# Optimization experiments

Measured on AMD Instinct MI355X. Metric: run time of the kernel, lower is better.

Reference implementation:

```python
import math
import jax
import jax.numpy as jnp
from jax import lax

D_MODEL = 2048
BATCH = 4
SEQ = 2048
DEPTH = 1
DEC_BATCH = 128
DEC_SEQ = 4
PAST_LEN = 2048
PAGE_SIZE = 128

N_HEADS = 16
N_KV_HEADS = 4
D_HEAD = 64
ATTN_W = N_HEADS * D_HEAD
KV_W = N_KV_HEADS * D_HEAD
IDX_HEADS = 8
D_IDX = 64
TOPK_MAX = 256
Q_BLOCK = 128
S5_W = D_MODEL // 2
S5_GROUP = 16
S5_GROUPS = S5_W // S5_GROUP
S5_STATE = 64
STEP_MIN = 0.001
STEP_MAX = 0.1
D_FF = 11 * D_MODEL // 4
CONV_W = 3
EPS = 1e-6
IN_SPLITS = (ATTN_W, KV_W, KV_W, IDX_HEADS * D_IDX, D_IDX, IDX_HEADS, S5_W, D_MODEL, D_MODEL)
IN_COLS = sum(IN_SPLITS)


def _rmsnorm(x, g):
    xf = x.astype(jnp.float32)
    y = xf * lax.rsqrt(jnp.mean(xf * xf, axis=-1, keepdims=True) + EPS) * g.astype(jnp.float32)
    return y.astype(x.dtype)


def _dsa_block(q, qi, wi, qpos, k, v, ki, kpos):
    b, t = q.shape[0], q.shape[1]
    k_sel = min(TOPK_MAX, k.shape[1] // 4)
    logits = jax.nn.relu(jnp.einsum('bthd,bsd->btsh', qi.astype(jnp.float32), ki.astype(jnp.float32)) * (D_IDX ** -0.5))
    score = jnp.einsum('btsh,bth->bts', logits, wi.astype(jnp.float32) * (IDX_HEADS ** -0.5))
    causal = kpos[None, :] <= qpos[:, None]
    score = jnp.where(causal[None], score, -jnp.inf)
    _, idx = lax.top_k(score, k_sel)
    valid = kpos[idx] <= qpos[None, :, None]
    gather = jax.vmap(lambda rows, ii: rows[ii])
    k_g = gather(k, idx).astype(jnp.float32)
    v_g = gather(v, idx).astype(jnp.float32)
    qg = q.reshape(b, t, N_KV_HEADS, N_HEADS // N_KV_HEADS, D_HEAD).astype(jnp.float32)
    s = jnp.einsum('btngd,btjnd->btngj', qg, k_g) * (D_HEAD ** -0.5)
    s = jnp.where(valid[:, :, None, None, :], s, -jnp.inf)
    p = jax.nn.softmax(s, axis=-1)
    o = jnp.einsum('btngj,btjnd->btngd', p, v_g)
    return o.reshape(b, t, ATTN_W).astype(q.dtype)


def _dsa_attend(q, qi, wi, qpos, k, v, ki, kpos):
    b, t = q.shape[0], q.shape[1]
    if t > Q_BLOCK and t % Q_BLOCK == 0:
        nb = t // Q_BLOCK

        def blocks(a):
            return jnp.moveaxis(a.reshape(b, nb, Q_BLOCK, *a.shape[2:]), 1, 0)

        out = lax.map(lambda args: _dsa_block(*args, k, v, ki, kpos),
                      (blocks(q), blocks(qi), blocks(wi), qpos.reshape(nb, Q_BLOCK)))
        return jnp.moveaxis(out, 0, 1).reshape(b, t, ATTN_W)
    return _dsa_block(q, qi, wi, qpos, k, v, ki, kpos)


def _lin_combine(left, right):
    a1, b1 = left
    a2, b2 = right
    return a2 * a1, a2 * b1 + b2


def _s5(u, x0_re, x0_im, a_re, a_im, log_step, b_re, b_im, c_re, c_im, d_skip):
    b, t = u.shape[0], u.shape[1]
    f32 = jnp.float32
    uf = u.astype(f32).reshape(b, t, S5_GROUPS, S5_GROUP)
    lam = lax.complex(a_re.astype(f32), a_im.astype(f32))
    step = jnp.exp(log_step.astype(f32))[:, None]
    lam_bar = jnp.exp(lam * step)
    b_bar = ((lam_bar - 1.0) / lam)[..., None] * lax.complex(b_re.astype(f32), b_im.astype(f32))
    bu = jnp.einsum('gpc,btgc->btgp', b_bar, uf.astype(jnp.complex64))
    x0 = lax.complex(x0_re.astype(f32), x0_im.astype(f32))
    bu = bu.at[:, 0].add(lam_bar[None] * x0)
    decay = jnp.broadcast_to(lam_bar, bu.shape)
    _, xs = lax.associative_scan(_lin_combine, (decay, bu), axis=1)
    c = lax.complex(c_re.astype(f32), c_im.astype(f32))
    y = jnp.real(jnp.einsum('gcp,btgp->btgc', c, xs)) + d_skip.astype(f32).reshape(S5_GROUPS, S5_GROUP) * uf
    last = xs[:, -1]
    return y.reshape(b, t, S5_W), jnp.real(last), jnp.imag(last)


def _conv_ffn(h, conv_state, w_up, conv_w, conv_b, w_down):
    t = h.shape[1]
    up = h @ w_up
    padded = jnp.concatenate([conv_state.astype(up.dtype), up], axis=1)
    mixed = conv_b
    for j in range(CONV_W):
        mixed = mixed + conv_w[j] * padded[:, j:j + t]
    gate, val = jnp.split(mixed, 2, axis=-1)
    out = (jax.nn.silu(gate) * val) @ w_down
    return out, padded[:, t:]


def _split_points():
    pts, acc = [], 0
    for w in IN_SPLITS[:-1]:
        acc += w
        pts.append(acc)
    return pts


def _layer(x, k_past, v_past, ki_past, s_re, s_im, conv_state, lp):
    (norm_mix, w_in, w_attn_proj, a_re, a_im, log_step, b_re, b_im, c_re, c_im, d_skip,
     w_glu, w_out, norm_ffn, w_up, conv_w, conv_b, w_down) = lp
    b, t = x.shape[0], x.shape[1]
    h = _rmsnorm(x, norm_mix)
    proj = h @ w_in
    q, k, v, qi, ki, wi, u, ga, gb = jnp.split(proj, _split_points(), axis=-1)
    q = q.reshape(b, t, N_HEADS, D_HEAD)
    k = k.reshape(b, t, N_KV_HEADS, D_HEAD)
    v = v.reshape(b, t, N_KV_HEADS, D_HEAD)
    qi = qi.reshape(b, t, IDX_HEADS, D_IDX)
    past = k_past.shape[1]
    k_all = jnp.concatenate([k_past.astype(k.dtype), k], axis=1)
    v_all = jnp.concatenate([v_past.astype(v.dtype), v], axis=1)
    ki_all = jnp.concatenate([ki_past.astype(ki.dtype), ki], axis=1)
    kpos = jnp.arange(past + t, dtype=jnp.int32)
    qpos = past + jnp.arange(t, dtype=jnp.int32)
    attn = _dsa_attend(q, qi, wi, qpos, k_all, v_all, ki_all, kpos)
    y_a = attn @ w_attn_proj
    s5_y, new_re, new_im = _s5(u, s_re, s_im, a_re, a_im, log_step, b_re, b_im, c_re, c_im, d_skip)
    z = jax.nn.gelu(s5_y).astype(x.dtype)
    glu_a, glu_g = jnp.split(z @ w_glu, 2, axis=-1)
    y_b = glu_a * jax.nn.sigmoid(glu_g)
    merged = jax.nn.sigmoid(ga) * y_a + jax.nn.sigmoid(gb) * y_b
    x = x + merged @ w_out
    ffn, new_conv = _conv_ffn(_rmsnorm(x, norm_ffn), conv_state, w_up, conv_w, conv_b, w_down)
    x = x + ffn
    return x, k, v, ki, new_re, new_im, new_conv


def setup_inputs(seed: int = 0) -> dict:
    key = jax.random.key(seed)
    ks = iter(jax.random.split(key, 40))
    f32 = jnp.float32

    def nrm(shape, scale):
        return jax.random.normal(next(ks), shape, f32) * scale

    n_pages = PAST_LEN // PAGE_SIZE
    n_pool = (DEC_BATCH * n_pages * 5) // 4
    page_table = jax.random.permutation(next(ks), n_pool)[:DEC_BATCH * n_pages].reshape(DEC_BATCH, n_pages).astype(jnp.int32)
    a_im_init = jnp.pi * jnp.arange(S5_STATE, dtype=f32)
    inp = {
        "x_prompt": nrm((BATCH, SEQ, D_MODEL), 1.0),
        "x_sample": nrm((DEC_BATCH, DEC_SEQ, D_MODEL), 1.0),
        "cache_k": nrm((DEPTH, n_pool, PAGE_SIZE, N_KV_HEADS, D_HEAD), 1.0),
        "cache_v": nrm((DEPTH, n_pool, PAGE_SIZE, N_KV_HEADS, D_HEAD), 1.0),
        "cache_kidx": nrm((DEPTH, n_pool, PAGE_SIZE, D_IDX), 1.0),
        "state_s5_re": nrm((DEPTH, DEC_BATCH, S5_GROUPS, S5_STATE), 0.3),
        "state_s5_im": nrm((DEPTH, DEC_BATCH, S5_GROUPS, S5_STATE), 0.3),
        "state_ffn_conv": nrm((DEPTH, DEC_BATCH, CONV_W - 1, 2 * D_FF), 1.0),
        "page_table": page_table,
        "norm_mix": 1.0 + nrm((DEPTH, D_MODEL), 0.02),
        "w_in": nrm((DEPTH, D_MODEL, IN_COLS), D_MODEL ** -0.5),
        "w_attn_proj": nrm((DEPTH, ATTN_W, D_MODEL), ATTN_W ** -0.5),
        "s5_a_re": -0.5 + nrm((DEPTH, S5_GROUPS, S5_STATE), 0.01),
        "s5_a_im": a_im_init + nrm((DEPTH, S5_GROUPS, S5_STATE), 0.01),
        "s5_log_step": jax.random.uniform(next(ks), (DEPTH, S5_GROUPS), f32, math.log(STEP_MIN), math.log(STEP_MAX)),
        "s5_b_re": nrm((DEPTH, S5_GROUPS, S5_STATE, S5_GROUP), (2 * S5_GROUP) ** -0.5),
        "s5_b_im": nrm((DEPTH, S5_GROUPS, S5_STATE, S5_GROUP), (2 * S5_GROUP) ** -0.5),
        "s5_c_re": nrm((DEPTH, S5_GROUPS, S5_GROUP, S5_STATE), (2 * S5_STATE) ** -0.5),
        "s5_c_im": nrm((DEPTH, S5_GROUPS, S5_GROUP, S5_STATE), (2 * S5_STATE) ** -0.5),
        "s5_d": nrm((DEPTH, S5_W), 1.0),
        "w_glu": nrm((DEPTH, S5_W, 2 * D_MODEL), S5_W ** -0.5),
        "w_out": nrm((DEPTH, D_MODEL, D_MODEL), D_MODEL ** -0.5),
        "norm_ffn": 1.0 + nrm((DEPTH, D_MODEL), 0.02),
        "w_up": nrm((DEPTH, D_MODEL, 2 * D_FF), D_MODEL ** -0.5),
        "conv_w": nrm((DEPTH, CONV_W, 2 * D_FF), CONV_W ** -0.5),
        "conv_b": nrm((DEPTH, 2 * D_FF), 0.02),
        "w_down": nrm((DEPTH, D_FF, D_MODEL), D_FF ** -0.5),
        "norm_final": 1.0 + nrm((D_MODEL,), 0.02),
    }
    return inp


def reference(x_prompt, x_sample, cache_k, cache_v, cache_kidx, state_s5_re, state_s5_im, state_ffn_conv,
              page_table, norm_mix, w_in, w_attn_proj, s5_a_re, s5_a_im, s5_log_step, s5_b_re, s5_b_im,
              s5_c_re, s5_c_im, s5_d, w_glu, w_out, norm_ffn, w_up, conv_w, conv_b, w_down, norm_final):
    xp, xs = x_prompt, x_sample
    bp, bs = xp.shape[0], xs.shape[0]
    kp_l, vp_l, kip_l, srp_l, sip_l, cp_l = [], [], [], [], [], []
    ks_l, vs_l, kis_l, srs_l, sis_l, cs_l = [], [], [], [], [], []
    for l in range(DEPTH):
        lp = (norm_mix[l], w_in[l], w_attn_proj[l], s5_a_re[l], s5_a_im[l], s5_log_step[l],
              s5_b_re[l], s5_b_im[l], s5_c_re[l], s5_c_im[l], s5_d[l], w_glu[l], w_out[l],
              norm_ffn[l], w_up[l], conv_w[l], conv_b[l], w_down[l])
        zk = jnp.zeros((bp, 0, N_KV_HEADS, D_HEAD), xp.dtype)
        zki = jnp.zeros((bp, 0, D_IDX), xp.dtype)
        zs = jnp.zeros((bp, S5_GROUPS, S5_STATE), jnp.float32)
        zc = jnp.zeros((bp, CONV_W - 1, 2 * D_FF), xp.dtype)
        xp, kp, vp, kip, srp, sip, cp = _layer(xp, zk, zk, zki, zs, zs, zc, lp)
        pk = cache_k[l][page_table].reshape(bs, -1, N_KV_HEADS, D_HEAD)
        pv = cache_v[l][page_table].reshape(bs, -1, N_KV_HEADS, D_HEAD)
        pki = cache_kidx[l][page_table].reshape(bs, -1, D_IDX)
        xs, ksm, vsm, kism, srs, sis, cs = _layer(xs, pk, pv, pki, state_s5_re[l], state_s5_im[l],
                                                 state_ffn_conv[l], lp)
        kp_l.append(kp); vp_l.append(vp); kip_l.append(kip); srp_l.append(srp); sip_l.append(sip); cp_l.append(cp)
        ks_l.append(ksm); vs_l.append(vsm); kis_l.append(kism); srs_l.append(srs); sis_l.append(sis); cs_l.append(cs)
    y_prompt = _rmsnorm(xp, norm_final)
    y_sample = _rmsnorm(xs, norm_final)
    return (y_prompt, y_sample,
            jnp.stack(kp_l), jnp.stack(vp_l), jnp.stack(kip_l), jnp.stack(srp_l), jnp.stack(sip_l), jnp.stack(cp_l),
            jnp.stack(ks_l), jnp.stack(vs_l), jnp.stack(kis_l), jnp.stack(srs_l), jnp.stack(sis_l), jnp.stack(cs_l))
```

## Files before the change

kernel.hip:

```cpp
#include <hip/hip_runtime.h>
#include <cstdio>
#include <cstdint>
namespace pg8 {
#define PG8_LAS __attribute__((address_space(3)))
typedef unsigned short bf16_t;
typedef short bf16x8 __attribute__((ext_vector_type(8)));
typedef float f32x4 __attribute__((ext_vector_type(4)));
typedef unsigned u32x4 __attribute__((ext_vector_type(4)));
typedef unsigned u32x2 __attribute__((ext_vector_type(2)));
constexpr int BM = 256, BK = 64, HALF = 128, HTB = HALF * BK * 2  , STAGE_BYTES = 8 * HTB, NXCD = 8, WGM = 8;
__host__ __device__ __forceinline__ int lds_byte(int r, int c) { const int st = (r >> 4) * 2 + (c >> 5), rr = r & 15, cc = c & 31, ob = rr * 64 + cc * 2; return st * 1024 + (ob ^ (((ob >> 9) & 1) << 5)); }
__host__ __device__ __forceinline__ void stage_rc(int b, int& R, int& C) { const int st = b / 1024, sb = b % 1024, swz = sb ^ (((sb >> 9) & 1) << 5); R = (st >> 1) * 16 + swz / 64; C = (st & 1) * 32 + (swz % 64) / 2; }
__host__ __device__ __forceinline__ int perm32(int rho) { const int n = rho >> 4, i = rho & 15; return 8 * (i >> 2) + 4 * n + (i & 3); }

struct Unit { int pm, pn, kofs; };
struct Gemm { const bf16_t* A; const bf16_t* Bt; int lda, ldb, K; };

struct StaticOrder {
    int nM, nN, nwg, G, c;
    __host__ __device__ void init(int M, int N, int G_, int c_) { nM = M / BM; nN = N / BM; nwg = nM * nN; G = G_; c = c_; }
    __host__ __device__ bool next(int i, Unit& u) const {
        const long L = (long)i * G + c; if (L >= nwg) return false;
        int wgid = (int)L; { const int q = nwg / NXCD, r = nwg % NXCD, xcd = wgid % NXCD, off = wgid / NXCD; wgid = (xcd < r ? xcd * (q + 1) : r * (q + 1) + (xcd - r) * q) + off; }
        const int nig = WGM * nN, gid = wgid / nig, fm = gid * WGM, gsz = (nM - fm) < WGM ? (nM - fm) : WGM;
// ... 698 lines not shown
        if (r < I3) { p0_transpose_item<3>(INF(21), 2048, 2048, 2048, nullptr, WSP(bf16, WS_WO), scr, r, F.lane); continue; } r -= I3;
        if (r < I4) { p0_transpose_item<4>(INF(23), 2048, DFF2, DFF2, INF(22), WSP(bf16, WS_WUP), scr, r, F.lane); continue; } r -= I4;
        p0_transpose_item<5>(INF(26), DFF, 2048, 2048, nullptr, WSP(bf16, WS_WDN), scr, r, F.lane);
    }
}

#define MFMA32(a, b, c) __builtin_amdgcn_mfma_f32_32x32x16_bf16((a), (b), (c), 0, 0, 0)
__device__ __forceinline__ s16x4 tr_read(unsigned lds_addr) { s16x4 r; asm volatile("ds_read_b64_tr_b16 %0, %1\n\ts_waitcnt lgkmcnt(0)" : "=&v"(r) : "v"(lds_addr) : "memory"); return r; }
__device__ __forceinline__ float gelu_tanh(float x) {
    const float t = 1.5957691216057308f * (x + 0.044715f * x * x * x);
    return x * sigmoidf_(t);
}
struct S5Const { bf16x8 Bf[2][2]; bf16x8 Cf[8]; bf16x8 Df; float lbr[2], lbi[2]; };
__device__ __forceinline__ void s5_consts(Frame& F, int g, S5Const& C) {
    const int r32 = F.lane & 31, hi = F.lane >> 5;
    const float step = expf(INF(14)[g]);
#pragma unroll
    for (int pg = 0; pg < 2; ++pg) {
        const int p = 32 * pg + r32; const float ar = INF(12)[g * 64 + p], ai = INF(13)[g * 64 + p];
        const float e = expf(ar * step), lr = e * cosf(ai * step), li = e * sinf(ai * step);
        C.lbr[pg] = lr; C.lbi[pg] = li;
        const float den = 1.0f / (ar * ar + ai * ai), cr = ((lr - 1.f) * ar + li * ai) * den, ci = (li * ar - (lr - 1.f) * ai) * den;
        const float* bre = INF(15) + (size_t)(g * 64 + p) * 16 + 8 * hi; const float* bim = INF(16) + (size_t)(g * 64 + p) * 16 + 8 * hi;
#pragma unroll
        for (int j = 0; j < 8; ++j) { const float br = bre[j], bi = bim[j]; C.Bf[pg][0][j] = (short)f2bf(cr * br - ci * bi); C.Bf[pg][1][j] = (short)f2bf(cr * bi + ci * br); }
    }
#pragma unroll
    for (int s = 0; s < 8; ++s)
#pragma unroll
        for (int j = 0; j < 8; ++j) { const int kap = 16 * s + 8 * hi + j, blk = kap >> 5, p = 32 * (blk & 1) + (kap & 31); float v = 0.f;
            if (r32 < 16) v = (blk < 2) ? INF(17)[(size_t)(g * 16 + r32) * 64 + p] : -INF(18)[(size_t)(g * 16 + r32) * 64 + p];
            C.Cf[s][j] = (short)f2bf(v); }
#pragma unroll
    for (int j = 0; j < 8; ++j) C.Df[j] = (short)((r32 < 16 && 8 * hi + j == r32) ? f2bf(INF(19)[g * 16 + r32]) : 0u);
}
__device__ __forceinline__ f32x16 s5_ytile(const f32x16 (&x)[4], const bf16x8& ua, const S5Const& C, LAS unsigned char* img, int lane) {
    const int r32 = lane & 31, hi = lane >> 5;
#pragma unroll
    for (int blk = 0; blk < 4; ++blk)
#pragma unroll
        for (int g4 = 0; g4 < 4; ++g4) { v2u w; w.x = pk2(x[blk][4 * g4], x[blk][4 * g4 + 1]); w.y = pk2(x[blk][4 * g4 + 2], x[blk][4 * g4 + 3]);
            *(LAS v2u*)(img + (32 * blk + r32) * 64 + 8 * (2 * g4 + hi)) = w; }
    LDS_WAIT(); asm volatile("" ::: "memory");
    const unsigned base = (unsigned)(size_t)img;
    const int i16 = lane & 15, q = i16 >> 2, p = i16 & 3, bk = (lane >> 4) & 1;
    f32x16 y = {};
#pragma unroll
    for (int s = 0; s < 8; ++s) {
        const s16x4 lo = tr_read(base + (16 * s + 8 * hi + q) * 64 + 8 * (4 * bk + p));
        const s16x4 hh = tr_read(base + (16 * s + 8 * hi + 4 + q) * 64 + 8 * (4 * bk + p));
        const bf16x8 xa = __builtin_shufflevector(lo, hh, 0, 1, 2, 3, 4, 5, 6, 7);
        y = MFMA32(xa, C.Cf[s], y);
    }
    y = MFMA32(ua, C.Df, y);
    return y;
}
__device__ __forceinline__ void s5_unit(Frame& F, int bp, int g) {
    const int lane = F.lane, w = F.wave, r32 = lane & 31, hi = lane >> 5;
    LAS unsigned char* img = F.lds + w * 8192;
    LAS float* EL = (LAS float*)(F.lds + 65536);
    S5Const C; s5_consts(F, g, C);
    const bf16* U = WSP(bf16, WS_U); bf16* Z = WSP(bf16, WS_Z);
    const int rho = r32, rb = 2 * bp + ((rho >> 2) & 1), rtau = (rho & 3) + 4 * (rho >> 3);
    const bf16* ubase = U + (size_t)(rb * 2048 + 256 * w + rtau) * 1024 + g * 16 + 8 * hi;
    float xr[2] = {0.f, 0.f}, xi[2] = {0.f, 0.f};
    for (int tt = 0; tt < 16; ++tt) {
        const bf16x8 ua = *(const bf16x8*)(ubase + (size_t)tt * 16 * 1024);
        f32x16 acc[4];
#pragma unroll
        for (int blk = 0; blk < 4; ++blk) acc[blk] = MFMA32(ua, C.Bf[blk & 1][blk >> 1], (f32x16){});
#pragma unroll
        for (int pg = 0; pg < 2; ++pg)
#pragma unroll
            for (int r = 0; r < 16; ++r) { const float nr = C.lbr[pg] * xr[pg] - C.lbi[pg] * xi[pg] + acc[pg][r], ni = C.lbr[pg] * xi[pg] + C.lbi[pg] * xr[pg] + acc[2 + pg][r]; xr[pg] = nr; xi[pg] = ni; }
    }
#pragma unroll
    for (int pg = 0; pg < 2; ++pg) { EL[(w * 4 + pg * 2 + 0) * 64 + lane] = xr[pg]; EL[(w * 4 + pg * 2 + 1) * 64 + lane] = xi[pg]; }
    __syncthreads();
#pragma unroll
    for (int pg = 0; pg < 2; ++pg) {
        float pr = C.lbr[pg], pi = C.lbi[pg];
#pragma unroll
        for (int k = 0; k < 8; ++k) { const float nr = pr * pr - pi * pi, ni = 2.f * pr * pi; pr = nr; pi = ni; }
        float cr = 0.f, ci = 0.f;
        for (int ww = 0; ww < w; ++ww) { const float er = EL[(ww * 4 + pg * 2 + 0) * 64 + lane], ei = EL[(ww * 4 + pg * 2 + 1) * 64 + lane];
            const float nr = pr * cr - pi * ci + er, ni = pr * ci + pi * cr + ei; cr = nr; ci = ni; }
        xr[pg] = cr; xi[pg] = ci;
    }
    for (int tt = 0; tt < 16; ++tt) {
        const bf16x8 ua = *(const bf16x8*)(ubase + (size_t)tt * 16 * 1024);
        f32x16 acc[4];
#pragma unroll
        for (int blk = 0; blk < 4; ++blk) acc[blk] = MFMA32(ua, C.Bf[blk & 1][blk >> 1], (f32x16){});
#pragma unroll
        for (int pg = 0; pg < 2; ++pg)
#pragma unroll
            for (int r = 0; r < 16; ++r) { const float nr = C.lbr[pg] * xr[pg] - C.lbi[pg] * xi[pg] + acc[pg][r], ni = C.lbr[pg] * xi[pg] + C.lbi[pg] * xr[pg] + acc[2 + pg][r]; xr[pg] = nr; xi[pg] = ni; acc[pg][r] = nr; acc[2 + pg][r] = ni; }
        const f32x16 y = s5_ytile(acc, ua, C, img, lane);
        if (r32 < 16) {
#pragma unroll
            for (int r = 0; r < 16; ++r) { const int orho = (r & 3) + 8 * (r >> 2) + 4 * hi, ob = 2 * bp + ((orho >> 2) & 1), otau = (orho & 3) + 4 * (orho >> 3);
                Z[(size_t)(ob * 2048 + 256 * w + 16 * tt + otau) * 1024 + g * 16 + r32] = (bf16)f2bf(gelu_tanh(y[r])); }
        }
        LDS_WAIT(); asm volatile("" ::: "memory");
    }
    if (w == 7) {
#pragma unroll
        for (int pg = 0; pg < 2; ++pg) { const size_t o = (size_t)((2 * bp + hi) * 64 + g) * 64 + 32 * pg + r32; F.out[O_SRP + o] = xr[pg]; F.out[O_SIP + o] = xi[pg]; }
    }
    {
        const int T = 8 * bp + w;
        const bf16x8 ua = *(const bf16x8*)(U + (size_t)(MP + 32 * T + r32) * 1024 + g * 16 + 8 * hi);
        f32x16 acc[4];
#pragma unroll
        for (int blk = 0; blk < 4; ++blk) acc[blk] = MFMA32(ua, C.Bf[blk & 1][blk >> 1], (f32x16){});
#pragma unroll
        for (int pg = 0; pg < 2; ++pg)
#pragma unroll
            for (int k4 = 0; k4 < 4; ++k4) { const size_t so = (size_t)((8 * T + 2 * k4 + hi) * 64 + g) * 64 + 32 * pg + r32; float sr = INF(5)[so], si = INF(6)[so];
#pragma unroll
                for (int t = 0; t < 4; ++t) { const int r = 4 * k4 + t; const float nr = C.lbr[pg] * sr - C.lbi[pg] * si + acc[pg][r], ni = C.lbr[pg] * si + C.lbi[pg] * sr + acc[2 + pg][r]; sr = nr; si = ni; acc[pg][r] = nr; acc[2 + pg][r] = ni; }
                F.out[O_SRS + so] = sr; F.out[O_SIS + so] = si; }
        const f32x16 y = s5_ytile(acc, ua, C, img, lane);
        if (r32 < 16) {
#pragma unroll
            for (int r = 0; r < 16; ++r) { const int orho = (r & 3) + 8 * (r >> 2) + 4 * hi; Z[(size_t)(MP + 32 * T + orho) * 1024 + g * 16 + r32] = (bf16)f2bf(gelu_tanh(y[r])); }
        }
        LDS_WAIT();
    }
    __syncthreads();
}

__device__ __forceinline__ unsigned wave_incl_scan(unsigned v, int lane) {
#pragma unroll
    for (int o = 1; o < 64; o <<= 1) { const unsigned t = __shfl_up(v, o); if (lane >= o) v += t; }
    return v;
}
__device__ __forceinline__ unsigned fkey(float f) { const unsigned u = __float_as_uint(f); return (u & 0x80000000u) ? ~u : (u | 0x80000000u); }
template <int MODE> __device__ __forceinline__ void select_query(const float* row, int n_valid, LAS unsigned* hist  , LAS unsigned* mwords  , unsigned* mout, int q32, unsigned* list, int lane) {
    constexpr int NJ = MODE == 0 ? 8 : 9;
    const int L = (n_valid + 255) >> 8;
    unsigned key[NJ][4];
#pragma unroll
    for (int j = 0; j < NJ; ++j) {
        f32x4 v = {0.f, 0.f, 0.f, 0.f};
        if (j < L) v = *(const f32x4*)(row + 256 * j + 4 * lane);
#pragma unroll
        for (int i = 0; i < 4; ++i) { const int kv = 256 * j + 4 * lane + i; key[j][i] = (j < L && kv < n_valid) ? fkey(v[i]) : 0u; }
    }
    unsigned T = 0u, need = 256u; bool all = (n_valid <= 256);
    if (!all) {
#pragma unroll 1
        for (int lvl = 3; lvl >= 0; --lvl) {
            const int sh = 8 * lvl;
            hist[lane] = 0u; hist[64 + lane] = 0u; hist[128 + lane] = 0u; hist[192 + lane] = 0u;
            LDS_WAIT();
            const unsigned pmask = lvl == 3 ? 0u : (0xffffffffu << (sh + 8));
#pragma unroll
            for (int j = 0; j < NJ; ++j) if (j < L) {
#pragma unroll
                for (int i = 0; i < 4; ++i) { const unsigned k = key[j][i]; if (k != 0u && ((k ^ T) & pmask) == 0u) __hip_atomic_fetch_add(&hist[(k >> sh) & 255u], 1u, __ATOMIC_RELAXED, __HIP_MEMORY_SCOPE_WORKGROUP); } }
            LDS_WAIT();
            const unsigned c0 = hist[4 * lane], c1 = hist[4 * lane + 1], c2 = hist[4 * lane + 2], c3 = hist[4 * lane + 3];
            const unsigned tl = c0 + c1 + c2 + c3, incl = wave_incl_scan(tl, lane), tot = __shfl(incl, 63);
            unsigned run = tot - incl;
            int fb = -1; unsigned fab = 0u;
            if (run < need && need <= run + c3) { fb = 4 * lane + 3; fab = run; } run += c3;
            if (fb < 0 && run < need && need <= run + c2) { fb = 4 * lane + 2; fab = run; } run += c2;
            if (fb < 0 && run < need && need <= run + c1) { fb = 4 * lane + 1; fab = run; } run += c1;
            if (fb < 0 && run < need && need <= run + c0) { fb = 4 * lane + 0; fab = run; }
            const unsigned long long bal = __ballot(fb >= 0);
            const int src = bal ? (int)__builtin_ctzll(bal) : 0;
            const int bsel = __shfl(fb, src); const unsigned above = __shfl(fab, src);
            T |= ((unsigned)(bsel < 0 ? 0 : bsel)) << sh; need -= above;
            LDS_WAIT();
        }
    }
    unsigned eqtot = 0u;
    if (!all) { unsigned c = 0u;
#pragma unroll
        for (int j = 0; j < NJ; ++j)
#pragma unroll
            for (int i = 0; i < 4; ++i) c += (key[j][i] == T) ? 1u : 0u;
        eqtot = __shfl(wave_incl_scan(c, lane), 63); }
    const bool ties = !all && eqtot != need;
    unsigned nib[NJ]; unsigned ebase = 0u;
#pragma unroll
    for (int j = 0; j < NJ; ++j) {
        unsigned nb = 0u;
        if (all) {
#pragma unroll
            for (int i = 0; i < 4; ++i) nb |= (key[j][i] != 0u) ? (1u << i) : 0u;
        } else if (!ties) {
#pragma unroll
            for (int i = 0; i < 4; ++i) nb |= (key[j][i] >= T && key[j][i] != 0u) ? (1u << i) : 0u;
        } else {
            unsigned cnt = 0u;
#pragma unroll
            for (int i = 0; i < 4; ++i) cnt += (key[j][i] == T) ? 1u : 0u;
            const unsigned incl = wave_incl_scan(cnt, lane); unsigned run = ebase + incl - cnt; ebase += __shfl(incl, 63);
#pragma unroll
            for (int i = 0; i < 4; ++i) { const bool e = key[j][i] == T; if (key[j][i] > T || (e && run < need)) nb |= 1u << i; run += e ? 1u : 0u; }
        }
        nib[j] = nb;
    }
    if (MODE == 0) {
        mwords[lane] = 0u; LDS_WAIT();
#pragma unroll
        for (int j = 0; j < 8; ++j) if (nib[j]) __hip_atomic_fetch_or(&mwords[(lane & 1) * 32 + 4 * j + (lane >> 4)], nib[j] << (4 * ((lane & 15) >> 1)), __ATOMIC_RELAXED, __HIP_MEMORY_SCOPE_WORKGROUP);
        LDS_WAIT();
        const unsigned wv = mwords[lane];
        mout[((lane & 31) * 2 + (lane >> 5)) * 32 + q32] = wv;
        LDS_WAIT();
    } else {
        unsigned base = 0u;
#pragma unroll
        for (int j = 0; j < NJ; ++j) { const unsigned cnt = __builtin_popcount(nib[j]); const unsigned incl = wave_incl_scan(cnt, lane); unsigned pos = base + incl - cnt; base += __shfl(incl, 63);
#pragma unroll
            for (int i = 0; i < 4; ++i) if ((nib[j] >> i) & 1u) { if (pos < 256u) list[pos] = (unsigned)(256 * j + 4 * lane + i); ++pos; } }
    }
}
__device__ __forceinline__ float dpp_sum8(float v) {
    v += __uint_as_float(__builtin_amdgcn_update_dpp(0u, __float_as_uint(v), 0xB1, 0xf, 0xf, true));
    v += __uint_as_float(__builtin_amdgcn_update_dpp(0u, __float_as_uint(v), 0x4E, 0xf, 0xf, true));
    v += __uint_as_float(__builtin_amdgcn_update_dpp(0u, __float_as_uint(v), 0x141, 0xf, 0xf, true));
    return v;
}
__device__ __forceinline__ float dpp_sum16(float v) {
    v = dpp_sum8(v);
    v += __uint_as_float(__builtin_amdgcn_update_dpp(0u, __float_as_uint(v), 0x140, 0xf, 0xf, true));
    return v;
}
__device__ __forceinline__ float dpp_max16(float v) {
    v = fmaxf(v, __uint_as_float(__builtin_amdgcn_update_dpp(0u, __float_as_uint(v), 0xB1, 0xf, 0xf, true)));
    v = fmaxf(v, __uint_as_float(__builtin_amdgcn_update_dpp(0u, __float_as_uint(v), 0x4E, 0xf, 0xf, true)));
    v = fmaxf(v, __uint_as_float(__builtin_amdgcn_update_dpp(0u, __float_as_uint(v), 0x141, 0xf, 0xf, true)));
    v = fmaxf(v, __uint_as_float(__builtin_amdgcn_update_dpp(0u, __float_as_uint(v), 0x140, 0xf, 0xf, true)));
    return v;
}
constexpr float IDX_SCALE = 0.125f * 0.35355339059327373f;
constexpr int QIL_PITCH = 1040;
__device__ __forceinline__ void idx_unit_prompt(Frame& F, int b, int qb) {
    const int lane = F.lane, w = F.wave, r32 = lane & 31, hi = lane >> 5;
    const int R0 = b * 2048 + 32 * qb;
    const bf16* QI = WSP(bf16, WS_QI); const bf16* KI = WSP(bf16, WS_KI); float* SC = WSP(float, WS_SCP);
    LAS unsigned char* qil = F.lds;
    LAS unsigned* hist = (LAS unsigned*)(F.lds + 40960) + w * 256;
    LAS unsigned* mw = (LAS unsigned*)(F.lds + 49152) + w * 64;
    { const int row = F.tid >> 4, ch = F.tid & 15; const v4u* src = (const v4u*)(QI + (size_t)(R0 + row) * 512) + ch * 4;
#pragma unroll
      for (int i = 0; i < 4; ++i) *(LAS v4u*)(qil + row * QIL_PITCH + (ch * 4 + i) * 16) = src[i]; }
    float wq[8];
    { const f32x4 a = *(const f32x4*)(WSP(float, WS_WI) + (size_t)(R0 + r32) * 8), c = *(const f32x4*)(WSP(float, WS_WI) + (size_t)(R0 + r32) * 8 + 4);
#pragma unroll
      for (int h = 0; h < 4; ++h) { wq[h] = a[h] * IDX_SCALE; wq[4 + h] = c[h] * IDX_SCALE; } }
    __syncthreads();
    for (int kb = w; kb <= qb; kb += 8) {
        bf16x8 af[4];
#pragma unroll
        for (int ks = 0; ks < 4; ++ks) af[ks] = *(const bf16x8*)(KI + (size_t)(b * 2048 + 32 * kb + r32) * 64 + 16 * ks + 8 * hi);
        f32x16 sc = {};
#pragma unroll 1
        for (int h = 0; h < 8; ++h) {
            f32x16 acc = {}; const float wqh = wq[h];
#pragma unroll
            for (int ks = 0; ks < 4; ++ks) { const bf16x8 bfr = *(const LAS bf16x8*)(qil + r32 * QIL_PITCH + h * 128 + ks * 32 + hi * 16); acc = MFMA32(af[ks], bfr, acc); }
#pragma unroll
            for (int r = 0; r < 16; ++r) sc[r] += fmaxf(acc[r], 0.f) * wqh;
        }
#pragma unroll
        for (int k4 = 0; k4 < 4; ++k4) *(f32x4*)(SC + (size_t)(R0 + r32) * 2048 + 32 * kb + 8 * k4 + 4 * hi) = (f32x4){sc[4 * k4], sc[4 * k4 + 1], sc[4 * k4 + 2], sc[4 * k4 + 3]};
    }
    VM_WAIT(); __syncthreads();
    unsigned* mout = WSP(unsigned, WS_MASK) + (size_t)(b * 64 + qb) * 2048;
    for (int qq = w; qq < 32; qq += 8) select_query<0>(SC + (size_t)(R0 + qq) * 2048, 32 * qb + qq + 1, hist, mw, mout, qq, nullptr, lane);
    __syncthreads();
}
__device__ __forceinline__ void idx_unit_sample(Frame& F, int b) {
    const int lane = F.lane, w = F.wave, r32 = lane & 31, hi = lane >> 5, t = r32 >> 3, h = r32 & 7;
    const bf16* QI = WSP(bf16, WS_QI); const bf16* KI = WSP(bf16, WS_KI); float* SC = WSP(float, WS_SCS);
    LAS unsigned* hist = (LAS unsigned*)(F.lds + 40960) + w * 256;
    const int* PTB = (const int*)F.in[8] + b * 16;
    bf16x8 bfr[4];
#pragma unroll
    for (int ks = 0; ks < 4; ++ks) bfr[ks] = *(const bf16x8*)(QI + (size_t)(MP + 4 * b + t) * 512 + h * 64 + 16 * ks + 8 * hi);
    const float wq = WSP(float, WS_WI)[(size_t)(MP + 4 * b + t) * 8 + h] * IDX_SCALE;
    for (int kb = w; kb < 65; kb += 8) {
        bf16x8 af[4];
        if (kb < 64) {
            const int kv = 32 * kb + r32, page = PTB[kv >> 7];
            const float* src = INF(4) + ((size_t)page * 128 + (kv & 127)) * 64 + 8 * hi;
#pragma unroll
            for (int ks = 0; ks < 4; ++ks) { const f32x4 a = *(const f32x4*)(src + 16 * ks), c = *(const f32x4*)(src + 16 * ks + 4); const v4u pk = pack8(a, c); af[ks] = __builtin_bit_cast(bf16x8, pk); }
        } else {
// ... 74 lines not shown
#pragma unroll
    for (int j = 0; j < 4; ++j)
#pragma unroll
        for (int c = 0; c < 4; ++c) ored[(w * 16 + j * 4 + c) * 64 + lane] = o[j][c];
    __syncthreads();
    {
        const int part = w, j = part >> 1, c0 = 2 * (part & 1);
        float tot = 0.f;
#pragma unroll
        for (int ww = 0; ww < 8; ++ww) tot += xs[ww * 16 + 4 * n + j];
        float a0 = 0.f, a1 = 0.f;
#pragma unroll
        for (int ww = 0; ww < 8; ++ww) { a0 += ored[(ww * 16 + j * 4 + c0) * 64 + lane]; a1 += ored[(ww * 16 + j * 4 + c0 + 1) * 64 + lane]; }
        const float inv = 1.0f / tot;
        *(unsigned*)(WSP(bf16, WS_O) + (size_t)row * 1024 + (4 * n + j) * 64 + 4 * d4 + c0) = pk2(a0 * inv, a1 * inv);
    }
    __syncthreads();
}

__device__ __forceinline__ void p7_convgate(Frame& F) {
    const int gw = F.vcu * 8 + F.wave, NGW = F.G * 8;
    const bf16* UP = WSP(bf16, WS_UP); bf16* ACT = WSP(bf16, WS_ACT);
    const float* cw = INF(24); const float* cb = INF(25); const float* cst = INF(7);
    for (int it = gw; it < (MROWS / 32) * 11; it += NGW) {
        const int rb = it / 11, cg = it % 11, c = cg * 512 + F.lane * 8;
        const size_t ucol = (size_t)(c >> 7) * 256 + (c & 127);
        float wg[3][8], wv[3][8], bg[8], bv[8];
#pragma unroll
        for (int j = 0; j < 3; ++j)
#pragma unroll
            for (int e = 0; e < 8; ++e) { wg[j][e] = cw[(size_t)j * DFF2 + c + e]; wv[j][e] = cw[(size_t)j * DFF2 + DFF + c + e]; }
#pragma unroll
        for (int e = 0; e < 8; ++e) { bg[e] = cb[c + e]; bv[e] = cb[DFF + c + e]; }
        f32x4 g2[2], g1[2], v2[2], v1[2];
        const int r0 = rb * 32;
#define loadrow(r_, g_, v_) do { const v4u a_ = *(const v4u*)(UP + (size_t)(r_) * DFF2 + ucol), bb_ = *(const v4u*)(UP + (size_t)(r_) * DFF2 + ucol + 128); unpack8(a_, g_[0], g_[1]); unpack8(bb_, v_[0], v_[1]); } while (0)
        if (r0 < MP && (r0 & 2047) != 0) { loadrow(r0 - 2, g2, v2); loadrow(r0 - 1, g1, v1); }
        else { g2[0] = g2[1] = g1[0] = g1[1] = v2[0] = v2[1] = v1[0] = v1[1] = (f32x4){0.f, 0.f, 0.f, 0.f}; }
        for (int rr = 0; rr < 32; ++rr) {
            const int r = r0 + rr;
            if (r >= MP && ((r - MP) & 3) == 0) {
                const float* s0 = cst + (size_t)((r - MP) >> 2) * 2 * DFF2; const float* s1 = s0 + DFF2;
                g2[0] = *(const f32x4*)(s0 + c); g2[1] = *(const f32x4*)(s0 + c + 4); v2[0] = *(const f32x4*)(s0 + DFF + c); v2[1] = *(const f32x4*)(s0 + DFF + c + 4);
                g1[0] = *(const f32x4*)(s1 + c); g1[1] = *(const f32x4*)(s1 + c + 4); v1[0] = *(const f32x4*)(s1 + DFF + c); v1[1] = *(const f32x4*)(s1 + DFF + c + 4);
            }
            f32x4 g0[2], v0[2]; loadrow(r, g0, v0);
            float o[8];
#pragma unroll
            for (int e = 0; e < 8; ++e) { const int hh = e >> 2, ee = e & 3;
                const float gm = bg[e] + wg[0][e] * g2[hh][ee] + wg[1][e] * g1[hh][ee] + wg[2][e] * g0[hh][ee];
                const float vm = bv[e] + wv[0][e] * v2[hh][ee] + wv[1][e] * v1[hh][ee] + wv[2][e] * v0[hh][ee];
                o[e] = gm * sigmoidf_(gm) * vm; }
            v4u ow; ow.x = pk2(o[0], o[1]); ow.y = pk2(o[2], o[3]); ow.z = pk2(o[4], o[5]); ow.w = pk2(o[6], o[7]);
            *(v4u*)(ACT + (size_t)r * DFF + c) = ow;
            g2[0] = g1[0]; g2[1] = g1[1]; v2[0] = v1[0]; v2[1] = v1[1]; g1[0] = g0[0]; g1[1] = g0[1]; v1[0] = v0[0]; v1[1] = v0[1];
        }
    }
}
#undef loadrow
__device__ __forceinline__ void p9_final(Frame& F) {
    const int gw = F.vcu * 8 + F.wave, NGW = F.G * 8;
    const float* gf = INF(27);
    for (int m = gw; m < MROWS; m += NGW) {
        GAS f32x4* yr = (GAS f32x4*)(F.out + (size_t)m * 2048) + F.lane; const f32x4* gr = (const f32x4*)gf + F.lane;
        f32x4 v[8]; float s = 0.f;
#pragma unroll
        for (int j = 0; j < 8; ++j) { v[j] = yr[64 * j]; s += (v[j][0] * v[j][0] + v[j][1] * v[j][1]) + (v[j][2] * v[j][2] + v[j][3] * v[j][3]); }
        const float rs = 1.0f / sqrtf(wave_sum(s) * (1.0f / 2048.0f) + EPS_);
#pragma unroll
        for (int j = 0; j < 8; ++j) yr[64 * j] = v[j] * rs * gr[64 * j];
    }
}

#define MFMA16(a, b, c) __builtin_amdgcn_mfma_f32_16x16x32_bf16((a), (b), (c), 0, 0, 0)
constexpr int SG_PITCH = 68;
template <int KW, int NSTG = 4> __device__ __forceinline__ void sg64(LAS float* red, const bf16* A, int lda, const bf16* B, int ldb, int wave, int lane, float (&out)[8]) {
    constexpr int NST = KW < NSTG ? KW : NSTG;
    const int fr = lane & 15, fq = lane >> 4;
    const bf16* ap = A + (size_t)fr * lda + wave * (KW * 32) + 8 * fq;
    const bf16* bp = B + (size_t)fr * ldb + wave * (KW * 32) + 8 * fq;
    f32x4 acc[4][4];
#pragma unroll
// ... 96 lines not shown
    XcdBarrier bar; bar.bar = (unsigned*)(F.ctl + CW_BAR) + args.li * XCD_BAR_WORDS; bar.x = 0; bar.st = nullptr;
    if (multi) bar = xcd_barrier_post((unsigned*)(F.ctl + CW_BAR) + args.li * XCD_BAR_WORDS, F.MISC + 8);
#ifndef PH_MASK
#define PH_MASK 0x3ff
#endif
#define IN(k) (((PH_MASK >> (k)) & 1) && lo <= (k) && (k) < hi)
#define SEAM(k) do { if (IN(k) && IN((k) + 1)) xcd_barrier(bar); } while (0)
    const int c = (int)blockIdx.x;

    if (IN(0)) { p0_prologue(F); SEAM(0); }

    if (IN(1)) {
        pg8::Gemm g{WSP(bf16, WS_XB), WSP(bf16, WS_WIN), 2048, 2048, 2048}; pg8::StaticOrder S; S.init(MROWS, NIN, F.G, c);
        EpiIn E{WSP(bf16, WS_Q), WSP(bf16, WS_KB), WSP(bf16, WS_VB), WSP(bf16, WS_QI), WSP(bf16, WS_KI), WSP(bf16, WS_U), WSP(bf16, WS_SGA), WSP(bf16, WS_SGB), WSP(float, WS_WI), WSP(float, WS_RS0), F.out};
        pg8::gemm_phase<EpiIn, pg8::StaticOrder, true, true>(F.lds + RING_OFF, g, S, E);
        SEAM(1);
    }

    if (IN(2)) {
#ifndef P2_MASK
#define P2_MASK 7
#endif
        const int qb0 = args.qoff;
        if (P2_MASK & 1) for (;;) { const int u = queue_pop(F, qb0 + 0); if (u >= 128) break; s5_unit(F, u & 1, u >> 1); }
        if (P2_MASK & 2) for (;;) { const int u = queue_pop(F, qb0 + 1); if (u >= 256) break; idx_unit_prompt(F, u & 3, 63 - (u >> 2)); }
        if (P2_MASK & 4) for (;;) { const int u = queue_pop(F, qb0 + 2); if (u >= 128) break; idx_unit_sample(F, u); }
        SEAM(2);
    }

    if (IN(3)) {
        {
        const attn_body::bf16* Qp = (const attn_body::bf16*)WSP(bf16, WS_Q);
        const int bh = F.vcu >> 2, s = F.vcu & 3;
#ifndef P3_MASK
#define P3_MASK 3
#endif
        if (F.G == 256 && (P3_MASK & 1)) {
            if (c & 1) { sattn_unit(F, c >> 2, c & 3); }
            for (int i = 0; i < 2; ++i)
                attn_body::attn_unit<8>(bh >> 4, bh & 15, i == 0 ? 7 - s : s, Qp, (const attn_body::bf16*)WSP(bf16, WS_KB), (const attn_body::bf16*)WSP(bf16, WS_VB), (attn_body::bf16*)WSP(bf16, WS_O),
                                        WSP(unsigned, WS_MASK), (char*)lds + RING_OFF, (char*)lds + AMASK_OFF);
        }
        if (P3_MASK & 2) for (int v = c; v < 512; v += F.G) { if (F.G == 256 && (c & 1) && v == c) continue; sattn_unit(F, v >> 2, v & 3); }
        }
        SEAM(3);
    }

    if (IN(4)) {
        if (!(args.flags & 1)) {
// ... 71 lines not shown
```

Before: 1.487 ms.

## Vectorize S5 constant loads, prefetch operands, use DPP scans, retile conv FFN

Several local micro-optimizations across phases. S5 constants and the conv weights and biases are loaded with vector f32x4 reads. The S5 u inputs and the indexer key fragments are software-prefetched ahead of use, and the S5 output tile batches eight transposed LDS reads behind a single wait. The wave inclusive scan moves to DPP row shifts and broadcasts, with readlane in place of shuffles. The conv FFN phase is retiled to 16-row units with grouped, prefetched row loads, and new flag bits can skip the phase-2 queues. The cost is higher register pressure and a less portable DPP scan.

```diff
diff --git a/kernel.hip b/kernel.hip
--- a/kernel.hip
+++ b/kernel.hip
@@ -744,17 +744,19 @@
         C.lbr[pg] = lr; C.lbi[pg] = li;
         const float den = 1.0f / (ar * ar + ai * ai), cr = ((lr - 1.f) * ar + li * ai) * den, ci = (li * ar - (lr - 1.f) * ai) * den;
         const float* bre = INF(15) + (size_t)(g * 64 + p) * 16 + 8 * hi; const float* bim = INF(16) + (size_t)(g * 64 + p) * 16 + 8 * hi;
-#pragma unroll
-        for (int j = 0; j < 8; ++j) { const float br = bre[j], bi = bim[j]; C.Bf[pg][0][j] = (short)f2bf(cr * br - ci * bi); C.Bf[pg][1][j] = (short)f2bf(cr * bi + ci * br); }
-    }
-#pragma unroll
-    for (int s = 0; s < 8; ++s)
-#pragma unroll
-        for (int j = 0; j < 8; ++j) { const int kap = 16 * s + 8 * hi + j, blk = kap >> 5, p = 32 * (blk & 1) + (kap & 31); float v = 0.f;
-            if (r32 < 16) v = (blk < 2) ? INF(17)[(size_t)(g * 16 + r32) * 64 + p] : -INF(18)[(size_t)(g * 16 + r32) * 64 + p];
-            C.Cf[s][j] = (short)f2bf(v); }
-#pragma unroll
-    for (int j = 0; j < 8; ++j) C.Df[j] = (short)((r32 < 16 && 8 * hi + j == r32) ? f2bf(INF(19)[g * 16 + r32]) : 0u);
+        { const f32x4 br0 = *(const f32x4*)bre, br1 = *(const f32x4*)(bre + 4), bi0 = *(const f32x4*)bim, bi1 = *(const f32x4*)(bim + 4);
+#pragma unroll
+          for (int j = 0; j < 8; ++j) { const float br = j < 4 ? br0[j & 3] : br1[j & 3], bi = j < 4 ? bi0[j & 3] : bi1[j & 3]; C.Bf[pg][0][j] = (short)f2bf(cr * br - ci * bi); C.Bf[pg][1][j] = (short)f2bf(cr * bi + ci * br); } }
+    }
+    const int ch = g * 16 + (r32 & 15); const float keep = r32 < 16 ? 1.f : 0.f;
+#pragma unroll
+    for (int s = 0; s < 8; ++s) { const int blk = s >> 1, p0 = 32 * (blk & 1) + 16 * (s & 1) + 8 * hi; const float* src = (blk < 2 ? INF(17) : INF(18)) + (size_t)ch * 64 + p0; const float sg = blk < 2 ? keep : -keep;
+        const f32x4 a = *(const f32x4*)src, b = *(const f32x4*)(src + 4);
+        C.Cf[s][0] = (short)f2bf(a[0] * sg); C.Cf[s][1] = (short)f2bf(a[1] * sg); C.Cf[s][2] = (short)f2bf(a[2] * sg); C.Cf[s][3] = (short)f2bf(a[3] * sg);
+        C.Cf[s][4] = (short)f2bf(b[0] * sg); C.Cf[s][5] = (short)f2bf(b[1] * sg); C.Cf[s][6] = (short)f2bf(b[2] * sg); C.Cf[s][7] = (short)f2bf(b[3] * sg); }
+    const float dv = INF(19)[ch] * keep;
+#pragma unroll
+    for (int j = 0; j < 8; ++j) C.Df[j] = (short)((8 * hi + j == r32) ? f2bf(dv) : 0u);
 }
 __device__ __forceinline__ f32x16 s5_ytile(const f32x16 (&x)[4], const bf16x8& ua, const S5Const& C, LAS unsigned char* img, int lane) {
     const int r32 = lane & 31, hi = lane >> 5;
@@ -768,11 +770,13 @@
     const int i16 = lane & 15, q = i16 >> 2, p = i16 & 3, bk = (lane >> 4) & 1;
     f32x16 y = {};
 #pragma unroll
-    for (int s = 0; s < 8; ++s) {
-        const s16x4 lo = tr_read(base + (16 * s + 8 * hi + q) * 64 + 8 * (4 * bk + p));
-        const s16x4 hh = tr_read(base + (16 * s + 8 * hi + 4 + q) * 64 + 8 * (4 * bk + p));
-        const bf16x8 xa = __builtin_shufflevector(lo, hh, 0, 1, 2, 3, 4, 5, 6, 7);
-        y = MFMA32(xa, C.Cf[s], y);
+    for (int sh = 0; sh < 2; ++sh) {
+        s16x4 t[8]; const unsigned a0 = base + (64 * sh + 8 * hi + q) * 64 + 8 * (4 * bk + p);
+        asm volatile("ds_read_b64_tr_b16 %0, %8\n\tds_read_b64_tr_b16 %1, %8 offset:256\n\tds_read_b64_tr_b16 %2, %8 offset:1024\n\tds_read_b64_tr_b16 %3, %8 offset:1280\n\t"
+                     "ds_read_b64_tr_b16 %4, %8 offset:2048\n\tds_read_b64_tr_b16 %5, %8 offset:2304\n\tds_read_b64_tr_b16 %6, %8 offset:3072\n\tds_read_b64_tr_b16 %7, %8 offset:3328\n\ts_waitcnt lgkmcnt(0)"
+                     : "=&v"(t[0]), "=&v"(t[1]), "=&v"(t[2]), "=&v"(t[3]), "=&v"(t[4]), "=&v"(t[5]), "=&v"(t[6]), "=&v"(t[7]) : "v"(a0) : "memory");
+#pragma unroll
+        for (int s2 = 0; s2 < 4; ++s2) { const bf16x8 xa = __builtin_shufflevector(t[2 * s2], t[2 * s2 + 1], 0, 1, 2, 3, 4, 5, 6, 7); y = MFMA32(xa, C.Cf[4 * sh + s2], y); }
     }
     y = MFMA32(ua, C.Df, y);
     return y;
@@ -786,8 +790,13 @@
     const int rho = r32, rb = 2 * bp + ((rho >> 2) & 1), rtau = (rho & 3) + 4 * (rho >> 3);
     const bf16* ubase = U + (size_t)(rb * 2048 + 256 * w + rtau) * 1024 + g * 16 + 8 * hi;
     float xr[2] = {0.f, 0.f}, xi[2] = {0.f, 0.f};
+    bf16x8 uq[4];
+#pragma unroll
+    for (int j = 0; j < 4; ++j) uq[j] = *(const bf16x8*)(ubase + (size_t)j * 16 * 1024);
+#pragma unroll 1
     for (int tt = 0; tt < 16; ++tt) {
-        const bf16x8 ua = *(const bf16x8*)(ubase + (size_t)tt * 16 * 1024);
+        const bf16x8 ua = uq[0]; uq[0] = uq[1]; uq[1] = uq[2]; uq[2] = uq[3];
+        if (tt + 4 < 16) uq[3] = *(const bf16x8*)(ubase + (size_t)(tt + 4) * 16 * 1024);
         f32x16 acc[4];
 #pragma unroll
         for (int blk = 0; blk < 4; ++blk) acc[blk] = MFMA32(ua, C.Bf[blk & 1][blk >> 1], (f32x16){});
@@ -809,8 +818,12 @@
             const float nr = pr * cr - pi * ci + er, ni = pr * ci + pi * cr + ei; cr = nr; ci = ni; }
         xr[pg] = cr; xi[pg] = ci;
     }
+#pragma unroll
+    for (int j = 0; j < 4; ++j) uq[j] = *(const bf16x8*)(ubase + (size_t)j * 16 * 1024);
+#pragma unroll 1
     for (int tt = 0; tt < 16; ++tt) {
-        const bf16x8 ua = *(const bf16x8*)(ubase + (size_t)tt * 16 * 1024);
+        const bf16x8 ua = uq[0]; uq[0] = uq[1]; uq[1] = uq[2]; uq[2] = uq[3];
+        if (tt + 4 < 16) uq[3] = *(const bf16x8*)(ubase + (size_t)(tt + 4) * 16 * 1024);
         f32x16 acc[4];
 #pragma unroll
         for (int blk = 0; blk < 4; ++blk) acc[blk] = MFMA32(ua, C.Bf[blk & 1][blk >> 1], (f32x16){});
@@ -854,10 +867,16 @@
 }
 
 __device__ __forceinline__ unsigned wave_incl_scan(unsigned v, int lane) {
-#pragma unroll
-    for (int o = 1; o < 64; o <<= 1) { const unsigned t = __shfl_up(v, o); if (lane >= o) v += t; }
+    (void)lane;
+    v += (unsigned)__builtin_amdgcn_update_dpp(0, (int)v, 0x111, 0xf, 0xf, true);
+    v += (unsigned)__builtin_amdgcn_update_dpp(0, (int)v, 0x112, 0xf, 0xf, true);
+    v += (unsigned)__builtin_amdgcn_update_dpp(0, (int)v, 0x114, 0xf, 0xf, true);
+    v += (unsigned)__builtin_amdgcn_update_dpp(0, (int)v, 0x118, 0xf, 0xf, true);
+    v += (unsigned)__builtin_amdgcn_update_dpp(0, (int)v, 0x142, 0xa, 0xf, false);
+    v += (unsigned)__builtin_amdgcn_update_dpp(0, (int)v, 0x143, 0xc, 0xf, false);
     return v;
 }
+__device__ __forceinline__ unsigned lane63(unsigned v) { return (unsigned)__builtin_amdgcn_readlane((int)v, 63); }
 __device__ __forceinline__ unsigned fkey(float f) { const unsigned u = __float_as_uint(f); return (u & 0x80000000u) ? ~u : (u | 0x80000000u); }
 template <int MODE> __device__ __forceinline__ void select_query(const float* row, int n_valid, LAS unsigned* hist  , LAS unsigned* mwords  , unsigned* mout, int q32, unsigned* list, int lane) {
     constexpr int NJ = MODE == 0 ? 8 : 9;
@@ -884,7 +903,7 @@
                 for (int i = 0; i < 4; ++i) { const unsigned k = key[j][i]; if (k != 0u && ((k ^ T) & pmask) == 0u) __hip_atomic_fetch_add(&hist[(k >> sh) & 255u], 1u, __ATOMIC_RELAXED, __HIP_MEMORY_SCOPE_WORKGROUP); } }
             LDS_WAIT();
             const unsigned c0 = hist[4 * lane], c1 = hist[4 * lane + 1], c2 = hist[4 * lane + 2], c3 = hist[4 * lane + 3];
-            const unsigned tl = c0 + c1 + c2 + c3, incl = wave_incl_scan(tl, lane), tot = __shfl(incl, 63);
+            const unsigned tl = c0 + c1 + c2 + c3, incl = wave_incl_scan(tl, lane), tot = lane63(incl);
             unsigned run = tot - incl;
             int fb = -1; unsigned fab = 0u;
             if (run < need && need <= run + c3) { fb = 4 * lane + 3; fab = run; } run += c3;
@@ -893,7 +912,7 @@
             if (fb < 0 && run < need && need <= run + c0) { fb = 4 * lane + 0; fab = run; }
             const unsigned long long bal = __ballot(fb >= 0);
             const int src = bal ? (int)__builtin_ctzll(bal) : 0;
-            const int bsel = __shfl(fb, src); const unsigned above = __shfl(fab, src);
+            const int bsel = __builtin_amdgcn_readlane(fb, src); const unsigned above = (unsigned)__builtin_amdgcn_readlane((int)fab, src);
             T |= ((unsigned)(bsel < 0 ? 0 : bsel)) << sh; need -= above;
             LDS_WAIT();
         }
@@ -904,7 +923,7 @@
         for (int j = 0; j < NJ; ++j)
 #pragma unroll
             for (int i = 0; i < 4; ++i) c += (key[j][i] == T) ? 1u : 0u;
-        eqtot = __shfl(wave_incl_scan(c, lane), 63); }
+        eqtot = lane63(wave_incl_scan(c, lane)); }
     const bool ties = !all && eqtot != need;
     unsigned nib[NJ]; unsigned ebase = 0u;
 #pragma unroll
@@ -920,7 +939,7 @@
             unsigned cnt = 0u;
 #pragma unroll
             for (int i = 0; i < 4; ++i) cnt += (key[j][i] == T) ? 1u : 0u;
-            const unsigned incl = wave_incl_scan(cnt, lane); unsigned run = ebase + incl - cnt; ebase += __shfl(incl, 63);
+            const unsigned incl = wave_incl_scan(cnt, lane); unsigned run = ebase + incl - cnt; ebase += lane63(incl);
 #pragma unroll
             for (int i = 0; i < 4; ++i) { const bool e = key[j][i] == T; if (key[j][i] > T || (e && run < need)) nb |= 1u << i; run += e ? 1u : 0u; }
         }
@@ -937,7 +956,7 @@
     } else {
         unsigned base = 0u;
 #pragma unroll
-        for (int j = 0; j < NJ; ++j) { const unsigned cnt = __builtin_popcount(nib[j]); const unsigned incl = wave_incl_scan(cnt, lane); unsigned pos = base + incl - cnt; base += __shfl(incl, 63);
+        for (int j = 0; j < NJ; ++j) { const unsigned cnt = __builtin_popcount(nib[j]); const unsigned incl = wave_incl_scan(cnt, lane); unsigned pos = base + incl - cnt; base += lane63(incl);
 #pragma unroll
             for (int i = 0; i < 4; ++i) if ((nib[j] >> i) & 1u) { if (pos < 256u) list[pos] = (unsigned)(256 * j + 4 * lane + i); ++pos; } }
     }
@@ -977,10 +996,16 @@
 #pragma unroll
       for (int h = 0; h < 4; ++h) { wq[h] = a[h] * IDX_SCALE; wq[4 + h] = c[h] * IDX_SCALE; } }
     __syncthreads();
+    bf16x8 af[4], afn[4];
+    if (w <= qb) {
+#pragma unroll
+        for (int ks = 0; ks < 4; ++ks) af[ks] = *(const bf16x8*)(KI + (size_t)(b * 2048 + 32 * w + r32) * 64 + 16 * ks + 8 * hi);
+    }
     for (int kb = w; kb <= qb; kb += 8) {
-        bf16x8 af[4];
-#pragma unroll
-        for (int ks = 0; ks < 4; ++ks) af[ks] = *(const bf16x8*)(KI + (size_t)(b * 2048 + 32 * kb + r32) * 64 + 16 * ks + 8 * hi);
+        if (kb + 8 <= qb) {
+#pragma unroll
+            for (int ks = 0; ks < 4; ++ks) afn[ks] = *(const bf16x8*)(KI + (size_t)(b * 2048 + 32 * (kb + 8) + r32) * 64 + 16 * ks + 8 * hi);
+        }
         f32x16 sc = {};
 #pragma unroll 1
         for (int h = 0; h < 8; ++h) {
@@ -992,6 +1017,8 @@
         }
 #pragma unroll
         for (int k4 = 0; k4 < 4; ++k4) *(f32x4*)(SC + (size_t)(R0 + r32) * 2048 + 32 * kb + 8 * k4 + 4 * hi) = (f32x4){sc[4 * k4], sc[4 * k4 + 1], sc[4 * k4 + 2], sc[4 * k4 + 3]};
+#pragma unroll
+        for (int ks = 0; ks < 4; ++ks) af[ks] = afn[ks];
     }
     VM_WAIT(); __syncthreads();
     unsigned* mout = WSP(unsigned, WS_MASK) + (size_t)(b * 64 + qb) * 2048;
@@ -1112,42 +1139,55 @@
     const int gw = F.vcu * 8 + F.wave, NGW = F.G * 8;
     const bf16* UP = WSP(bf16, WS_UP); bf16* ACT = WSP(bf16, WS_ACT);
     const float* cw = INF(24); const float* cb = INF(25); const float* cst = INF(7);
-    for (int it = gw; it < (MROWS / 32) * 11; it += NGW) {
+    for (int it = gw; it < (MROWS / 16) * 11; it += NGW) {
         const int rb = it / 11, cg = it % 11, c = cg * 512 + F.lane * 8;
         const size_t ucol = (size_t)(c >> 7) * 256 + (c & 127);
         float wg[3][8], wv[3][8], bg[8], bv[8];
 #pragma unroll
-        for (int j = 0; j < 3; ++j)
-#pragma unroll
-            for (int e = 0; e < 8; ++e) { wg[j][e] = cw[(size_t)j * DFF2 + c + e]; wv[j][e] = cw[(size_t)j * DFF2 + DFF + c + e]; }
-#pragma unroll
-        for (int e = 0; e < 8; ++e) { bg[e] = cb[c + e]; bv[e] = cb[DFF + c + e]; }
+        for (int j = 0; j < 3; ++j) { const f32x4 a0 = *(const f32x4*)(cw + (size_t)j * DFF2 + c), a1 = *(const f32x4*)(cw + (size_t)j * DFF2 + c + 4), b0 = *(const f32x4*)(cw + (size_t)j * DFF2 + DFF + c), b1 = *(const f32x4*)(cw + (size_t)j * DFF2 + DFF + c + 4);
+#pragma unroll
+            for (int e = 0; e < 4; ++e) { wg[j][e] = a0[e]; wg[j][4 + e] = a1[e]; wv[j][e] = b0[e]; wv[j][4 + e] = b1[e]; } }
+        { const f32x4 a0 = *(const f32x4*)(cb + c), a1 = *(const f32x4*)(cb + c + 4), b0 = *(const f32x4*)(cb + DFF + c), b1 = *(const f32x4*)(cb + DFF + c + 4);
+#pragma unroll
+          for (int e = 0; e < 4; ++e) { bg[e] = a0[e]; bg[4 + e] = a1[e]; bv[e] = b0[e]; bv[4 + e] = b1[e]; } }
+        const int r0 = rb * 16;
+        v4u cg_[4], cv_[4], ng_[4], nv_[4];
+#pragma unroll
+        for (int k = 0; k < 4; ++k) { cg_[k] = *(const v4u*)(UP + (size_t)(r0 + k) * DFF2 + ucol); cv_[k] = *(const v4u*)(UP + (size_t)(r0 + k) * DFF2 + ucol + 128); }
         f32x4 g2[2], g1[2], v2[2], v1[2];
-        const int r0 = rb * 32;
-#define loadrow(r_, g_, v_) do { const v4u a_ = *(const v4u*)(UP + (size_t)(r_) * DFF2 + ucol), bb_ = *(const v4u*)(UP + (size_t)(r_) * DFF2 + ucol + 128); unpack8(a_, g_[0], g_[1]); unpack8(bb_, v_[0], v_[1]); } while (0)
-        if (r0 < MP && (r0 & 2047) != 0) { loadrow(r0 - 2, g2, v2); loadrow(r0 - 1, g1, v1); }
+        if (r0 < MP && (r0 & 2047) != 0) { const v4u a = *(const v4u*)(UP + (size_t)(r0 - 2) * DFF2 + ucol), b = *(const v4u*)(UP + (size_t)(r0 - 2) * DFF2 + ucol + 128), a1 = *(const v4u*)(UP + (size_t)(r0 - 1) * DFF2 + ucol), b1 = *(const v4u*)(UP + (size_t)(r0 - 1) * DFF2 + ucol + 128);
+            unpack8(a, g2[0], g2[1]); unpack8(b, v2[0], v2[1]); unpack8(a1, g1[0], g1[1]); unpack8(b1, v1[0], v1[1]); }
         else { g2[0] = g2[1] = g1[0] = g1[1] = v2[0] = v2[1] = v1[0] = v1[1] = (f32x4){0.f, 0.f, 0.f, 0.f}; }
-        for (int rr = 0; rr < 32; ++rr) {
-            const int r = r0 + rr;
-            if (r >= MP && ((r - MP) & 3) == 0) {
-                const float* s0 = cst + (size_t)((r - MP) >> 2) * 2 * DFF2; const float* s1 = s0 + DFF2;
+#pragma unroll 1
+        for (int gq = 0; gq < 4; ++gq) {
+            const int rg = r0 + 4 * gq;
+            if (gq < 3) {
+#pragma unroll
+                for (int k = 0; k < 4; ++k) { ng_[k] = *(const v4u*)(UP + (size_t)(rg + 4 + k) * DFF2 + ucol); nv_[k] = *(const v4u*)(UP + (size_t)(rg + 4 + k) * DFF2 + ucol + 128); }
+            }
+            if (rg >= MP) {
+                const float* s0 = cst + (size_t)((rg - MP) >> 2) * 2 * DFF2; const float* s1 = s0 + DFF2;
                 g2[0] = *(const f32x4*)(s0 + c); g2[1] = *(const f32x4*)(s0 + c + 4); v2[0] = *(const f32x4*)(s0 + DFF + c); v2[1] = *(const f32x4*)(s0 + DFF + c + 4);
                 g1[0] = *(const f32x4*)(s1 + c); g1[1] = *(const f32x4*)(s1 + c + 4); v1[0] = *(const f32x4*)(s1 + DFF + c); v1[1] = *(const f32x4*)(s1 + DFF + c + 4);
             }
-            f32x4 g0[2], v0[2]; loadrow(r, g0, v0);
-            float o[8];
-#pragma unroll
-            for (int e = 0; e < 8; ++e) { const int hh = e >> 2, ee = e & 3;
-                const float gm = bg[e] + wg[0][e] * g2[hh][ee] + wg[1][e] * g1[hh][ee] + wg[2][e] * g0[hh][ee];
-                const float vm = bv[e] + wv[0][e] * v2[hh][ee] + wv[1][e] * v1[hh][ee] + wv[2][e] * v0[hh][ee];
-                o[e] = gm * sigmoidf_(gm) * vm; }
-            v4u ow; ow.x = pk2(o[0], o[1]); ow.y = pk2(o[2], o[3]); ow.z = pk2(o[4], o[5]); ow.w = pk2(o[6], o[7]);
-            *(v4u*)(ACT + (size_t)r * DFF + c) = ow;
-            g2[0] = g1[0]; g2[1] = g1[1]; v2[0] = v1[0]; v2[1] = v1[1]; g1[0] = g0[0]; g1[1] = g0[1]; v1[0] = v0[0]; v1[1] = v0[1];
-        }
-    }
-}
-#undef loadrow
+#pragma unroll
+            for (int k = 0; k < 4; ++k) {
+                f32x4 g0[2], v0[2]; unpack8(cg_[k], g0[0], g0[1]); unpack8(cv_[k], v0[0], v0[1]);
+                float o[8];
+#pragma unroll
+                for (int e = 0; e < 8; ++e) { const int hh = e >> 2, ee = e & 3;
+                    const float gm = bg[e] + wg[0][e] * g2[hh][ee] + wg[1][e] * g1[hh][ee] + wg[2][e] * g0[hh][ee];
+                    const float vm = bv[e] + wv[0][e] * v2[hh][ee] + wv[1][e] * v1[hh][ee] + wv[2][e] * v0[hh][ee];
+                    o[e] = gm * sigmoidf_(gm) * vm; }
+                v4u ow; ow.x = pk2(o[0], o[1]); ow.y = pk2(o[2], o[3]); ow.z = pk2(o[4], o[5]); ow.w = pk2(o[6], o[7]);
+                *(v4u*)(ACT + (size_t)(rg + k) * DFF + c) = ow;
+                g2[0] = g1[0]; g2[1] = g1[1]; v2[0] = v1[0]; v2[1] = v1[1]; g1[0] = g0[0]; g1[1] = g0[1]; v1[0] = v0[0]; v1[1] = v0[1];
+            }
+#pragma unroll
+            for (int k = 0; k < 4; ++k) { cg_[k] = ng_[k]; cv_[k] = nv_[k]; }
+        }
+    }
+}
 __device__ __forceinline__ void p9_final(Frame& F) {
     const int gw = F.vcu * 8 + F.wave, NGW = F.G * 8;
     const float* gf = INF(27);
@@ -1290,9 +1330,9 @@
 #define P2_MASK 7
 #endif
         const int qb0 = args.qoff;
-        if (P2_MASK & 1) for (;;) { const int u = queue_pop(F, qb0 + 0); if (u >= 128) break; s5_unit(F, u & 1, u >> 1); }
-        if (P2_MASK & 2) for (;;) { const int u = queue_pop(F, qb0 + 1); if (u >= 256) break; idx_unit_prompt(F, u & 3, 63 - (u >> 2)); }
-        if (P2_MASK & 4) for (;;) { const int u = queue_pop(F, qb0 + 2); if (u >= 128) break; idx_unit_sample(F, u); }
+        if ((P2_MASK & 1) && !(args.flags & 4)) for (;;) { const int u = queue_pop(F, qb0 + 0); if (u >= 128) break; s5_unit(F, u & 1, u >> 1); }
+        if ((P2_MASK & 2) && !(args.flags & 8)) for (;;) { const int u = queue_pop(F, qb0 + 1); if (u >= 256) break; idx_unit_prompt(F, u & 3, 63 - (u >> 2)); }
+        if ((P2_MASK & 4) && !(args.flags & 16)) for (;;) { const int u = queue_pop(F, qb0 + 2); if (u >= 128) break; idx_unit_sample(F, u); }
         SEAM(2);
     }
 
```

New measurement: 1.446 ms. 2.7% less time.
